# Kernel optimization log

Hardware: AMD Instinct MI355X
Metric: run time of the kernel (lower is better)

## Reference

```python
"""One layer of a bidirectional hybrid encoder trunk (Griffin-style parallel gated branches).

Inputs:
  x: (BATCH, SEQ, D_MODEL) float32 residual stream
  c: (BATCH, D_MODEL) float32 per-sequence conditioning vector
  per-layer parameters stacked on a leading DEPTH axis.
Output: (BATCH, SEQ, D_MODEL).

Token-mixing sub-layer: adaLN-modulated pre-RMSNorm -> one combined input projection whose
columns are split between (A) 2-D neighbourhood attention heads over the 64-wide token grid
with a learned 2-D relative-position bias and (B) differential-attention heads with ALiBi;
both use per-head QK RMS norm. Each branch is projected to D_MODEL, the two are merged by
per-channel sigmoid gates computed from the normalised input, then one output projection and
an adaLN gate on the residual. Channel-mixing sub-layer: adaLN-modulated pre-RMSNorm ->
gated MLP with a centred width-3 depthwise convolution over positions between the
up-projection and the GELU gate -> down-projection -> adaLN gate on the residual.
"""
import math
import jax
import jax.numpy as jnp
from jax import lax

D_MODEL = 1024
BATCH = 32
SEQ = 2048
DEPTH = 1

HEAD_DIM = 64
NA_HEADS = 8
NA_WIDTH = NA_HEADS * HEAD_DIM
DIFF_HEADS = 4
DIFF_QK_WIDTH = DIFF_HEADS * 2 * HEAD_DIM
DIFF_V_DIM = 2 * HEAD_DIM
DIFF_WIDTH = DIFF_HEADS * DIFF_V_DIM
IN_COLS = 3 * NA_WIDTH + 2 * DIFF_QK_WIDTH + DIFF_WIDTH
N_BRANCH = 2
GRID_W = 64
WIN_ROWS = 8
WIN_COLS = 16
Q_BLOCK = 128
D_FF = 2816
CONV_W = 3
N_MOD = 6
EPS = 1e-6


def rms_norm(x, gain):
    xf = x.astype(jnp.float32)
    y = xf * lax.rsqrt(jnp.mean(xf * xf, axis=-1, keepdims=True) + EPS)
    return (y * gain.astype(jnp.float32)).astype(x.dtype)


def alibi_slopes(n_heads):
    return jnp.asarray([2.0 ** (-8.0 * (h + 1) / n_heads) for h in range(n_heads)], dtype=jnp.float32)


def lambda_init_for(layer_idx):
    return 0.8 - 0.6 * math.exp(-0.3 * layer_idx)


def neighborhood_attention(q, k, v, rpb):
    """q, k, v: (B, S, H, Dh); rpb: (H, 2*WIN_ROWS-1, 2*WIN_COLS-1). Returns (B, S, H*Dh)."""
    b, s, h, dh = q.shape
    rows = s // GRID_W
    kr = min(WIN_ROWS, rows)
    kc = WIN_COLS
    qg = q.reshape(b, rows, GRID_W, h, dh)
    kg = k.reshape(b, rows, GRID_W, h, dh)
    vg = v.reshape(b, rows, GRID_W, h, dh)
    col = jnp.arange(GRID_W)
    col_idx = jnp.clip(col - kc // 2, 0, GRID_W - kc)[:, None] + jnp.arange(kc)[None, :]
    dc = col_idx - col[:, None] + (WIN_COLS - 1)
    r_idx = jnp.arange(rows)
    row_start = jnp.clip(r_idx - kr // 2, 0, rows - kr)
    scale = dh ** -0.5

    def one_row(args):
        q_row, r, r0 = args
        k_band = lax.dynamic_slice_in_dim(kg, r0, kr, axis=1)
        v_band = lax.dynamic_slice_in_dim(vg, r0, kr, axis=1)
        k_nb = k_band[:, :, col_idx]
        v_nb = v_band[:, :, col_idx]
        logits = jnp.einsum('bchd,brckhd->bhcrk', q_row, k_nb,
                            preferred_element_type=jnp.float32) * scale
        dr = r0 + jnp.arange(kr) - r + (WIN_ROWS - 1)
        bias = rpb[:, dr[None, :, None], dc[:, None, :]]
        logits = logits + bias.astype(jnp.float32)[None]
        p = jax.nn.softmax(logits.reshape(b, h, GRID_W, kr * kc), axis=-1)
        p = p.reshape(b, h, GRID_W, kr, kc).astype(v.dtype)
        return jnp.einsum('bhcrk,brckhd->bchd', p, v_nb)

    out = lax.map(one_row, (jnp.moveaxis(qg, 1, 0), r_idx, row_start))
    return jnp.moveaxis(out, 0, 1).reshape(b, s, h * dh)


def differential_attention(q, k, v, lam, lambda_init, subln_gain):
    """q, k: (B, S, H, 2, Dh); v: (B, S, H, 2*Dh). Bidirectional, ALiBi bias. Returns (B, S, H*2*Dh)."""
    b, s, h, _, dh = q.shape
    nb = s // Q_BLOCK
    slopes = alibi_slopes(h)
    pos = jnp.arange(s, dtype=jnp.float32)
    scale = dh ** -0.5
    qb = jnp.moveaxis(q.reshape(b, nb, Q_BLOCK, h, 2, dh), 1, 0)
    qpos = pos.reshape(nb, Q_BLOCK)

    def one_block(args):
        q_blk, tq = args
        logits = jnp.einsum('bqhcd,bkhcd->bhcqk', q_blk, k,
                            preferred_element_type=jnp.float32) * scale
        bias = -slopes[:, None, None] * jnp.abs(tq[:, None] - pos[None, :])
        p = jax.nn.softmax(logits + bias[None, :, None], axis=-1)
        a = p[:, :, 0] - lam * p[:, :, 1]
        return jnp.einsum('bhqk,bkhd->bqhd', a.astype(v.dtype), v)

    out = lax.map(one_block, (qb, qpos))
    out = jnp.moveaxis(out, 0, 1).reshape(b, s, h, -1)
    out = rms_norm(out, subln_gain) * (1.0 - lambda_init)
    return out.reshape(b, s, -1)


def depthwise_conv_centered(u, w, bias):
    """u: (B, S, C); w: (CONV_W, C); centred zero-padded depthwise conv over positions."""
    pad = CONV_W // 2
    s = u.shape[1]
    up = jnp.pad(u, ((0, 0), (pad, pad), (0, 0)))
    out = up[:, 0:s] * w[0]
    for i in range(1, CONV_W):
        out = out + up[:, i:i + s] * w[i]
    return out + bias


def setup_inputs(seed: int = 0) -> dict:
    key = jax.random.key(seed)
    ks = jax.random.split(key, 32)
    D = D_MODEL
    nrm = lambda k, shape, s: jax.random.normal(k, shape, dtype=jnp.float32) * s
    gain = lambda k, shape: 1.0 + nrm(k, shape, 0.02)
    return {
        "x": nrm(ks[0], (BATCH, SEQ, D), 1.0),
        "c": nrm(ks[1], (BATCH, D), 1.0),
        "ada_w": nrm(ks[2], (DEPTH, D, N_MOD * D), 0.5 * D ** -0.5),
        "ada_b": nrm(ks[3], (DEPTH, N_MOD * D), 0.02),
        "norm1_g": gain(ks[4], (DEPTH, D)),
        "w_in": nrm(ks[5], (DEPTH, D, IN_COLS), D ** -0.5),
        "na_q_g": gain(ks[6], (DEPTH, HEAD_DIM)),
        "na_k_g": gain(ks[7], (DEPTH, HEAD_DIM)),
        "na_rpb": nrm(ks[8], (DEPTH, NA_HEADS, 2 * WIN_ROWS - 1, 2 * WIN_COLS - 1), 0.1),
        "df_q_g": gain(ks[9], (DEPTH, HEAD_DIM)),
        "df_k_g": gain(ks[10], (DEPTH, HEAD_DIM)),
        "lam_q1": nrm(ks[11], (DEPTH, HEAD_DIM), 0.1),
        "lam_k1": nrm(ks[12], (DEPTH, HEAD_DIM), 0.1),
        "lam_q2": nrm(ks[13], (DEPTH, HEAD_DIM), 0.1),
        "lam_k2": nrm(ks[14], (DEPTH, HEAD_DIM), 0.1),
        "df_subln_g": gain(ks[15], (DEPTH, DIFF_V_DIM)),
        "w_na_proj": nrm(ks[16], (DEPTH, NA_WIDTH, D), NA_WIDTH ** -0.5),
        "w_df_proj": nrm(ks[17], (DEPTH, DIFF_WIDTH, D), DIFF_WIDTH ** -0.5),
        "w_gate": nrm(ks[18], (DEPTH, D, N_BRANCH * D), D ** -0.5),
        "b_gate": nrm(ks[19], (DEPTH, N_BRANCH * D), 0.02),
        "w_out": nrm(ks[20], (DEPTH, D, D), D ** -0.5),
        "norm2_g": gain(ks[21], (DEPTH, D)),
        "w_up": nrm(ks[22], (DEPTH, D, 2 * D_FF), D ** -0.5),
        "conv_w": nrm(ks[23], (DEPTH, CONV_W, 2 * D_FF), CONV_W ** -0.5),
        "conv_b": nrm(ks[24], (DEPTH, 2 * D_FF), 0.01),
        "w_down": nrm(ks[25], (DEPTH, D_FF, D), D_FF ** -0.5),
    }


def reference(x, c, ada_w, ada_b, norm1_g, w_in, na_q_g, na_k_g, na_rpb, df_q_g, df_k_g,
              lam_q1, lam_k1, lam_q2, lam_k2, df_subln_g, w_na_proj, w_df_proj, w_gate, b_gate,
              w_out, norm2_g, w_up, conv_w, conv_b, w_down):
    b, s, _ = x.shape
    splits = [NA_WIDTH, 2 * NA_WIDTH, 3 * NA_WIDTH, 3 * NA_WIDTH + DIFF_QK_WIDTH,
              3 * NA_WIDTH + 2 * DIFF_QK_WIDTH]
    c_act = jax.nn.silu(c)
    for l in range(DEPTH):
        lam_init = lambda_init_for(l)
        mod = (jnp.einsum('bd,de->be', c_act, ada_w[l]) + ada_b[l])[:, None, :]
        sh1, sc1, g1, sh2, sc2, g2 = jnp.split(mod, N_MOD, axis=-1)

        h = rms_norm(x, norm1_g[l]) * (1.0 + sc1) + sh1
        proj = jnp.einsum('bsd,de->bse', h, w_in[l])
        na_q, na_k, na_v, df_q, df_k, df_v = jnp.split(proj, splits, axis=-1)

        na_q = rms_norm(na_q.reshape(b, s, NA_HEADS, HEAD_DIM), na_q_g[l])
        na_k = rms_norm(na_k.reshape(b, s, NA_HEADS, HEAD_DIM), na_k_g[l])
        na_v = na_v.reshape(b, s, NA_HEADS, HEAD_DIM)
        y_na = neighborhood_attention(na_q, na_k, na_v, na_rpb[l])

        df_q = rms_norm(df_q.reshape(b, s, DIFF_HEADS, 2, HEAD_DIM), df_q_g[l])
        df_k = rms_norm(df_k.reshape(b, s, DIFF_HEADS, 2, HEAD_DIM), df_k_g[l])
        df_v = df_v.reshape(b, s, DIFF_HEADS, DIFF_V_DIM)
        lam = (jnp.exp(jnp.sum(lam_q1[l].astype(jnp.float32) * lam_k1[l].astype(jnp.float32)))
               - jnp.exp(jnp.sum(lam_q2[l].astype(jnp.float32) * lam_k2[l].astype(jnp.float32)))
               + lam_init)
        y_df = differential_attention(df_q, df_k, df_v, lam, lam_init, df_subln_g[l])

        ya = jnp.einsum('bse,ed->bsd', y_na, w_na_proj[l])
        yb = jnp.einsum('bse,ed->bsd', y_df, w_df_proj[l])
        gates = jax.nn.sigmoid(jnp.einsum('bsd,de->bse', h, w_gate[l]) + b_gate[l])
        ga, gb = jnp.split(gates, N_BRANCH, axis=-1)
        mixed = jnp.einsum('bsd,de->bse', ga * ya + gb * yb, w_out[l])
        x = x + g1 * mixed

        h2 = rms_norm(x, norm2_g[l]) * (1.0 + sc2) + sh2
        u = jnp.einsum('bsd,df->bsf', h2, w_up[l])
        u = depthwise_conv_centered(u, conv_w[l], conv_b[l])
        u_act, u_lin = jnp.split(u, 2, axis=-1)
        f = jnp.einsum('bsf,fd->bsd', jax.nn.gelu(u_act, approximate=False) * u_lin, w_down[l])
        x = x + g2 * f
    return x
```

## Files before the change

kernel.hip:

```cpp
#include <hip/hip_runtime.h>
#include <hip/hip_cooperative_groups.h>
#include <cstdio>
#include <cstdint>
namespace cg = cooperative_groups;
#ifndef PH_MASK
#define PH_MASK 0xff
#endif
#ifndef DUP_MASK
#define DUP_MASK 0
#endif

#define LAS __attribute__((address_space(3)))
typedef unsigned short bf16_t;
typedef short bf16x8 __attribute__((ext_vector_type(8)));
typedef float f32x4 __attribute__((ext_vector_type(4)));
typedef float f32x16 __attribute__((ext_vector_type(16)));
typedef float f32x2 __attribute__((ext_vector_type(2)));
typedef unsigned u32x4 __attribute__((ext_vector_type(4)));
typedef unsigned u32x2 __attribute__((ext_vector_type(2)));
typedef __bf16 bf16x2_t __attribute__((ext_vector_type(2)));

constexpr int M_TOK = 65536, DM = 1024, SEQ = 2048, NBATCH = 32, DFF = 2816, NUP = 5632, NMOD = 6144;
constexpr float EPS = 1e-6f, LOG2E = 1.4426950408889634f, QSCALE = 0.125f * 1.4426950408889634f;
constexpr int NWAVES = 8;
constexpr int LDS_BYTES = 131072 + 1024;

constexpr size_t MiB = 1u << 20;
constexpr size_t WS_MOD = 0;
constexpr size_t WS_BAR = 900 * 1024;
constexpr size_t WS_W1A = 1 * MiB;
constexpr size_t WS_WV = 9 * MiB;
constexpr size_t WS_WBR = 11 * MiB;
constexpr size_t WS_WOUT = 13 * MiB;
constexpr size_t WS_WUP = 15 * MiB;
constexpr size_t WS_WDN = 26 * MiB;
constexpr size_t WS_H = 32 * MiB + 4096;
constexpr size_t WS_QK = 161 * MiB;
constexpr size_t WS_GATES = 417 * MiB;
constexpr size_t WS_VT = 673 * MiB;
constexpr size_t WS_Y = 801 * MiB;
constexpr size_t WS_MIX = 161 * MiB;
constexpr size_t WS_ACT = 289 * MiB;
constexpr size_t WS_PARK = 929 * MiB;
constexpr size_t WS_H8 = 801 * MiB;
constexpr size_t WS_WG8 = 961 * MiB;
constexpr size_t WS_END = 963 * MiB;

struct Args {
    const float *x, *c, *ada_w, *ada_b, *norm1_g, *w_in, *na_q_g, *na_k_g, *na_rpb, *df_q_g, *df_k_g, *lam_q1, *lam_k1, *lam_q2, *lam_k2, *df_subln_g,
        *w_na_proj, *w_df_proj, *w_gate, *b_gate, *w_out, *norm2_g, *w_up, *conv_w, *conv_b, *w_down;
    float* out; unsigned char* ws;
};

__device__ __forceinline__ unsigned pk2(float lo, float hi) { f32x2 v = {lo, hi}; bf16x2_t b = __builtin_convertvector(v, bf16x2_t); return __builtin_bit_cast(unsigned, b); }
__device__ __forceinline__ float bf_lo(unsigned u) { return __uint_as_float(u << 16); }
__device__ __forceinline__ float bf_hi(unsigned u) { return __uint_as_float(u & 0xffff0000u); }
__device__ __forceinline__ float wave_sum(float v) {
#pragma unroll
    for (int o = 1; o < 64; o <<= 1) v += __shfl_xor(v, o);
    return v;
}
__device__ __forceinline__ f32x2 gelu_pk(f32x2 v) {
    const f32x2 av = __builtin_elementwise_abs(v), d = av * 0.2316418882f + 1.0f;
    f32x2 t; t.x = __builtin_amdgcn_rcpf(d.x); t.y = __builtin_amdgcn_rcpf(d.y);
    f32x2 q = t * 0.5307027145f + (-0.7265760135f); q = q * t + 0.7107068705f; q = q * t + (-0.142248368f); q = q * t + 0.127414796f; q = q * t;
    const f32x2 s = (v * v) * (-0.72134752044f);
    f32x2 e; e.x = __builtin_amdgcn_exp2f(s.x); e.y = __builtin_amdgcn_exp2f(s.y);
    const f32x2 m = v * (q * e), r = v - m;
    f32x2 o; o.x = v.x < 0.f ? m.x : r.x; o.y = v.y < 0.f ? m.y : r.y; return o;
}
__device__ __forceinline__ float dpp_rr1(float v) { return __int_as_float(__builtin_amdgcn_update_dpp(0, __float_as_int(v), 0x121, 0xF, 0xF, false)); }
__device__ __forceinline__ float dpp_rr15(float v) { return __int_as_float(__builtin_amdgcn_update_dpp(0, __float_as_int(v), 0x12F, 0xF, 0xF, false)); }
__device__ __forceinline__ float dpp_shr1(float old, float v) { return __int_as_float(__builtin_amdgcn_update_dpp(__float_as_int(old), __float_as_int(v), 0x111, 0xF, 0xF, false)); }
__device__ __forceinline__ float dpp_shl1(float old, float v) { return __int_as_float(__builtin_amdgcn_update_dpp(__float_as_int(old), __float_as_int(v), 0x101, 0xF, 0xF, false)); }
__device__ __forceinline__ float bperm(float v, int byteaddr) { return __int_as_float(__builtin_amdgcn_ds_bpermute(byteaddr, __float_as_int(v))); }
__device__ __forceinline__ float sigmoidf_(float x) { return __builtin_amdgcn_rcpf(1.0f + __builtin_amdgcn_exp2f(-x * LOG2E)); }

namespace pg8 {
constexpr int BM = 256, BK = 64, HALF = 128, HTB = HALF * BK * 2, STAGE_BYTES = 8 * HTB, NXCD = 8, WGM = 8;
__device__ __forceinline__ int lds_byte(int r, int c) { const int st = (r >> 4) * 2 + (c >> 5), rr = r & 15, cc = c & 31, ob = rr * 64 + cc * 2; return st * 1024 + (ob ^ (((ob >> 9) & 1) << 5)); }
__device__ __forceinline__ void stage_rc(int b, int& R, int& C) { const int st = b / 1024, sb = b % 1024, swz = sb ^ (((sb >> 9) & 1) << 5); R = (st >> 1) * 16 + swz / 64; C = (st & 1) * 32 + (swz % 64) / 2; }
__device__ __forceinline__ int perm32(int rho) { const int n = rho >> 4, i = rho & 15; return 8 * (i >> 2) + 4 * n + (i & 3); }

typedef int v8i_t __attribute__((ext_vector_type(8)));
typedef int v4i_t __attribute__((ext_vector_type(4)));
__device__ __forceinline__ v8i_t cat8(bf16x8 lo, bf16x8 hi) { const v4i_t a = __builtin_bit_cast(v4i_t, lo), b = __builtin_bit_cast(v4i_t, hi); return __builtin_shufflevector(a, b, 0, 1, 2, 3, 4, 5, 6, 7); }

struct Unit { int pm, pn, br; };

struct Sched {
    int nM, nN, nwg, G, c, pairs;
    const char* A; const char* B; unsigned a_tile, b_tile, a_br, b_br;
    __device__ __forceinline__ bool next(int i, Unit& u) const {
        int ii = i; u.br = 0; if (pairs == 0) { if (i >= nN || c >= nM) return false; u.pm = c; u.pn = i; return true; }
        if (pairs == 2) { ii = i >> 1; u.br = i & 1; }
        const long L = (long)ii * G + c; if (L >= nwg) return false;
        int wgid = (int)L; { const int q = nwg / NXCD, r = nwg % NXCD, xcd = wgid % NXCD, off = wgid / NXCD; wgid = (xcd < r ? xcd * (q + 1) : r * (q + 1) + (xcd - r) * q) + off; }
        const int nig = WGM * nN, gid = wgid / nig, fm = gid * WGM, gsz = (nM - fm) < WGM ? (nM - fm) : WGM;
        u.pm = fm + ((wgid % nig) % gsz); u.pn = (wgid % nig) / gsz; return true;
    }
    __device__ __forceinline__ const char* a_ptr(const Unit& u) const { return A + (size_t)u.pm * a_tile + (size_t)u.br * a_br; }
    __device__ __forceinline__ const char* b_ptr(const Unit& u) const { return B + (size_t)u.pn * b_tile + (size_t)u.br * b_br; }
};

struct Sched2 {
    int nM0, nN0, nwg0, nM1, nN1, nwg1, G, c;
    const char *A0, *B0, *A1, *B1; unsigned a_tile, b_tile;
    static __device__ __forceinline__ void map(int L, int nM, int nN, int nwg, Unit& u) {
        int wgid = L; { const int q = nwg / NXCD, r = nwg % NXCD, xcd = wgid % NXCD, off = wgid / NXCD; wgid = (xcd < r ? xcd * (q + 1) : r * (q + 1) + (xcd - r) * q) + off; }
        const int nig = WGM * nN, gid = wgid / nig, fm = gid * WGM, gsz = (nM - fm) < WGM ? (nM - fm) : WGM;
        u.pm = fm + ((wgid % nig) % gsz); u.pn = (wgid % nig) / gsz;
    }
    __device__ __forceinline__ bool next(int i, Unit& u) const {
        const long L = (long)i * G + c;
        if (L < nwg0) { u.br = 0; map((int)L, nM0, nN0, nwg0, u); return true; }
        if (L - nwg0 < nwg1) { u.br = 1; map((int)(L - nwg0), nM1, nN1, nwg1, u); return true; }
        return false;
    }
    __device__ __forceinline__ const char* a_ptr(const Unit& u) const { return (u.br ? A1 : A0) + (size_t)u.pm * a_tile; }
    __device__ __forceinline__ const char* b_ptr(const Unit& u) const { return (u.br ? B1 : B0) + (size_t)u.pn * b_tile; }
};

template <class Epi, bool STRIPS, bool FP8 = false, class SchedT = Sched>
__device__ __forceinline__ void gemm_phase(LAS unsigned char* lds, const int K, const int lda, const int ldb, const SchedT& S, const Epi& E) {
    int tid_ = threadIdx.x; asm volatile("" : "+v"(tid_));
    const int tid = tid_, wid = __builtin_amdgcn_readfirstlane(tid >> 6), lane = tid & 63, wr = wid >> 2, wc = wid & 3, fr = lane & 15, fq = lane >> 4;
    const int nt = K / BK;
    unsigned voffA, voffB;
    { int R, C; stage_rc(tid * 16, R, C); const int Rb = Epi::PERM ? ((R & ~31) + perm32(R & 31)) : R;
        const int Ra = R;
        voffA = (unsigned)(Ra * lda + C) * 2u; voffB = (unsigned)(Rb * ldb + C) * 2u; }
    const size_t pstep_voffA = (size_t)(STRIPS ? 62 : 64) * lda * 2, pstep_voffB = (size_t)64 * ldb * 2;
    const size_t kstep = (size_t)(BK * 2);
    const size_t hstepA = (size_t)(STRIPS ? 124 : 128) * lda * 2, hstepB = (size_t)HALF * ldb * 2;
    const unsigned ldsw = (unsigned)wid * 1024u;
    const int aoff = lds_byte(wr * 64 + fr, fq * 8), boff = lds_byte(wc * 32 + fr, fq * 8);
#define PG8_SA(b, h) (((b) * 2 + (h)) * HTB)
#define PG8_SB(b, h) ((4 + (b) * 2 + (h)) * HTB)
#define PG8_STAGE(bufoff, gbase, voff) do { _Pragma("unroll") for (int _i = 0; _i < 2; ++_i) \
        __builtin_amdgcn_global_load_lds((const unsigned*)((const char*)(gbase) + _i * pstep_##voff + (voff)), (LAS unsigned*)(lds + (bufoff) + ldsw + _i * 8192), 16, 0, 0); } while (0)
#define PG8_LDA(dst, b, h) do { _Pragma("unroll") for (int m = 0; m < 4; ++m) _Pragma("unroll") for (int k = 0; k < 2; ++k) dst[m][k] = *(const LAS bf16x8*)(lds + PG8_SA(b, h) + aoff + m * 2048 + k * 1024); } while (0)
#define PG8_LDB(dst, b, h) do { _Pragma("unroll") for (int n = 0; n < 2; ++n) _Pragma("unroll") for (int k = 0; k < 2; ++k) dst[n][k] = *(const LAS bf16x8*)(lds + PG8_SB(b, h) + boff + n * 2048 + k * 1024); } while (0)
#define PG8_MMA(ai, bj, At, Bt) do { __builtin_amdgcn_s_setprio(1); \
        if constexpr (FP8) {   \
            _Pragma("unroll") for (int m = 0; m < 4; ++m) _Pragma("unroll") for (int n = 0; n < 2; ++n) \
                acc[ai][bj][m][n] = __builtin_amdgcn_mfma_scale_f32_16x16x128_f8f6f4(cat8(Bt[n][0], Bt[n][1]), cat8(At[m][0], At[m][1]), acc[ai][bj][m][n], 0, 0, 0, 0, 0, 0);   \
        } else { \
            _Pragma("unroll") for (int m = 0; m < 4; ++m) _Pragma("unroll") for (int n = 0; n < 2; ++n) _Pragma("unroll") for (int k = 0; k < 2; ++k) \
                acc[ai][bj][m][n] = __builtin_amdgcn_mfma_f32_16x16x32_bf16(Bt[n][k], At[m][k], acc[ai][bj][m][n], 0, 0, 0); \
        } __builtin_amdgcn_s_setprio(0); } while (0)
#define PG8_WAIT_V(n) asm volatile("s_waitcnt vmcnt(" #n ")" ::: "memory")
#define PG8_WAIT_L(n) asm volatile("s_waitcnt lgkmcnt(" #n ")" ::: "memory")
#define PG8_BAR __builtin_amdgcn_s_barrier()
#define PG8_SCHED __builtin_amdgcn_sched_barrier(0)
    Unit cur, nxt; int ui = 0;
    if (!S.next(0, cur)) return;
    f32x4 acc[2][2][4][2];
#pragma unroll
    for (int a = 0; a < 2; ++a)
#pragma unroll
        for (int b = 0; b < 2; ++b)
#pragma unroll
            for (int m = 0; m < 4; ++m)
#pragma unroll
                for (int n = 0; n < 2; ++n) acc[a][b][m][n] = (f32x4){0.f, 0.f, 0.f, 0.f};
    bf16x8 At[4][2], B0[2][2], B1[2][2];
    const char* cA = S.a_ptr(cur); const char* cB = S.b_ptr(cur);
    PG8_STAGE(PG8_SB(0, 0), cB, voffB); PG8_STAGE(PG8_SB(0, 1), cB + hstepB, voffB); PG8_STAGE(PG8_SA(0, 0), cA, voffA); PG8_STAGE(PG8_SA(0, 1), cA + hstepA, voffA);
    if (wr == 1) PG8_BAR;
    PG8_WAIT_V(2); PG8_BAR;
    PG8_STAGE(PG8_SB(1, 0), cB + kstep, voffB); PG8_STAGE(PG8_SA(1, 0), cA + kstep, voffA); PG8_STAGE(PG8_SB(1, 1), cB + hstepB + kstep, voffB);
    PG8_WAIT_V(6); PG8_BAR;
    for (;;) {
        const bool has_next = S.next(ui + 1, nxt);
        const char* nA = has_next ? S.a_ptr(nxt) : cA; const char* nB = has_next ? S.b_ptr(nxt) : cB;
#pragma unroll 1
        for (int t = 0; t < nt; t += 2) {
            const bool last = (t == nt - 2);
            const char* a1 = cA + (size_t)(t + 1) * kstep;
            const char* a2 = last ? nA : cA + (size_t)(t + 2) * kstep; const char* b2 = last ? nB : cB + (size_t)(t + 2) * kstep;
            const char* a3 = a2 + kstep; const char* b3 = b2 + kstep;
            PG8_LDB(B0, 0, 0); PG8_LDB(B1, 0, 1); PG8_SCHED; PG8_LDA(At, 0, 0); PG8_STAGE(PG8_SA(1, 1), a1 + hstepA, voffA);
            PG8_WAIT_V(8); PG8_WAIT_L(0); PG8_BAR; PG8_MMA(0, 0, At, B0); PG8_MMA(0, 1, At, B1); PG8_BAR; PG8_SCHED;
            PG8_LDA(At, 0, 1); PG8_STAGE(PG8_SB(0, 0), b2, voffB); PG8_STAGE(PG8_SB(0, 1), b2 + hstepB, voffB); PG8_STAGE(PG8_SA(0, 0), a2, voffA);
            PG8_WAIT_V(8); PG8_WAIT_L(0); PG8_BAR; PG8_MMA(1, 0, At, B0); PG8_MMA(1, 1, At, B1); PG8_BAR; PG8_SCHED;
            PG8_LDB(B0, 1, 0); PG8_LDB(B1, 1, 1); PG8_SCHED; PG8_LDA(At, 1, 0); PG8_STAGE(PG8_SA(0, 1), a2 + hstepA, voffA);
            PG8_WAIT_V(8); PG8_WAIT_L(0); PG8_BAR; PG8_MMA(0, 0, At, B0); PG8_MMA(0, 1, At, B1); PG8_BAR; PG8_SCHED;
            PG8_LDA(At, 1, 1); PG8_STAGE(PG8_SB(1, 0), b3, voffB); PG8_STAGE(PG8_SB(1, 1), b3 + hstepB, voffB); PG8_STAGE(PG8_SA(1, 0), a3, voffA);
            PG8_WAIT_V(8); PG8_WAIT_L(0); PG8_BAR; PG8_MMA(1, 0, At, B0); PG8_MMA(1, 1, At, B1); PG8_BAR; PG8_SCHED;
        }
        if (wr == 0) PG8_BAR;
        { int te_ = threadIdx.x; asm volatile("" : "+v"(te_));
          E(acc, cur, wr, wc, te_ & 15, (te_ >> 4) & 3); }
        if (!has_next) break;
#pragma unroll
        for (int a = 0; a < 2; ++a)
#pragma unroll
            for (int b = 0; b < 2; ++b)
#pragma unroll
                for (int m = 0; m < 4; ++m)
#pragma unroll
                    for (int n = 0; n < 2; ++n) acc[a][b][m][n] = (f32x4){0.f, 0.f, 0.f, 0.f};
        cur = nxt; cA = nA; cB = nB; ++ui;
        if (wr == 1) PG8_BAR;
    }
    PG8_WAIT_V(0);
    PG8_BAR;
#undef PG8_SA
#undef PG8_SB
#undef PG8_STAGE
#undef PG8_LDA
#undef PG8_LDB
#undef PG8_MMA
#undef PG8_WAIT_V
#undef PG8_WAIT_L
#undef PG8_BAR
#undef PG8_SCHED
}

typedef const f32x4 (&AccRef)[2][2][4][2];

struct EpiG1a {
    static constexpr bool PERM = true;
    bf16_t* QK; bf16_t* GATES; const float* gtab; const float* b_gate;
    __device__ __forceinline__ void operator()(AccRef acc, const Unit& u, int wr, int wc, int fr, int fq) const {
        const int row0 = u.pm * BM + wr * 64 + fr;
        if (u.pn < 8) {
            const int region = u.pn >> 1; const float* g = gtab + region * 64;
            const float qs = (region == 0 || region == 2) ? QSCALE : 1.0f;
            const f32x4 gv00 = *(const f32x4*)(g + 8 * fq) * qs, gv01 = *(const f32x4*)(g + 8 * fq + 4) * qs, gv10 = *(const f32x4*)(g + 32 + 8 * fq) * qs, gv11 = *(const f32x4*)(g + 32 + 8 * fq + 4) * qs;
            const int col0 = u.pn * 256 + 64 * wc + 8 * fq;
#pragma unroll
            for (int ai = 0; ai < 2; ++ai)
#pragma unroll
                for (int m = 0; m < 4; ++m) {
                    float ss = 0.f;
#pragma unroll
                    for (int bj = 0; bj < 2; ++bj)
#pragma unroll
                        for (int n = 0; n < 2; ++n) { const f32x4 v = acc[ai][bj][m][n]; ss += (v[0] * v[0] + v[1] * v[1]) + (v[2] * v[2] + v[3] * v[3]); }
                    ss += __shfl_xor(ss, 16); ss += __shfl_xor(ss, 32);
                    const float rstd = rsqrtf(ss * (1.0f / 64.0f) + EPS);
                    bf16_t* rowp = QK + (size_t)(row0 + ai * HALF + m * 16) * 2048 + col0;
#pragma unroll
                    for (int bj = 0; bj < 2; ++bj) { const f32x4 v0 = acc[ai][bj][m][0] * rstd * (bj ? gv10 : gv00), v1 = acc[ai][bj][m][1] * rstd * (bj ? gv11 : gv01);
                        u32x4 w; w.x = pk2(v0[0], v0[1]); w.y = pk2(v0[2], v0[3]); w.z = pk2(v1[0], v1[1]); w.w = pk2(v1[2], v1[3]);
                        *(u32x4*)(rowp + 32 * bj) = w; }
                }
        } else {
            const int col0 = (u.pn - 8) * 256 + 64 * wc + 8 * fq;
            const f32x4 bv00 = *(const f32x4*)(b_gate + col0), bv01 = *(const f32x4*)(b_gate + col0 + 4), bv10 = *(const f32x4*)(b_gate + col0 + 32), bv11 = *(const f32x4*)(b_gate + col0 + 36);
#pragma unroll
            for (int ai = 0; ai < 2; ++ai)
#pragma unroll
                for (int m = 0; m < 4; ++m) { bf16_t* rowp = GATES + (size_t)(row0 + ai * HALF + m * 16) * 2048 + col0;
#pragma unroll
                    for (int bj = 0; bj < 2; ++bj) { const f32x4 v0 = acc[ai][bj][m][0] + (bj ? bv10 : bv00), v1 = acc[ai][bj][m][1] + (bj ? bv11 : bv01);
                        u32x4 w; w.x = pk2(sigmoidf_(v0[0]), sigmoidf_(v0[1])); w.y = pk2(sigmoidf_(v0[2]), sigmoidf_(v0[3]));
                        w.z = pk2(sigmoidf_(v1[0]), sigmoidf_(v1[1])); w.w = pk2(sigmoidf_(v1[2]), sigmoidf_(v1[3]));
                        *(u32x4*)(rowp + 32 * bj) = w; } }
        }
    }
};
struct EpiGate {
    static constexpr bool PERM = true;
    bf16_t* GATES; const float* b_gate;
    __device__ __forceinline__ void operator()(AccRef acc, const Unit& u, int wr, int wc, int fr_in, int fq_in) const {
        int fr = fr_in, fq = fq_in; asm volatile("" : "+v"(fr), "+v"(fq));
        const int row0 = u.pm * BM + wr * 64 + fr;
        const int col0 = u.pn * 256 + 64 * wc + 8 * fq;
#pragma unroll
        for (int ai = 0; ai < 2; ++ai)
#pragma unroll
            for (int m = 0; m < 4; ++m) { bf16_t* rowp = GATES + (size_t)(row0 + ai * HALF + m * 16) * 2048 + col0;
#pragma unroll
                for (int bj = 0; bj < 2; ++bj) { const f32x4 b0 = *(const f32x4*)(b_gate + col0 + 32 * bj), b1 = *(const f32x4*)(b_gate + col0 + 32 * bj + 4);
                    const f32x4 v0 = acc[ai][bj][m][0] * 0.03125f + b0, v1 = acc[ai][bj][m][1] * 0.03125f + b1;
                    u32x4 w; w.x = pk2(sigmoidf_(v0[0]), sigmoidf_(v0[1])); w.y = pk2(sigmoidf_(v0[2]), sigmoidf_(v0[3]));
                    w.z = pk2(sigmoidf_(v1[0]), sigmoidf_(v1[1])); w.w = pk2(sigmoidf_(v1[2]), sigmoidf_(v1[3]));
                    *(u32x4*)(rowp + 32 * bj) = w; } }
    }
};
struct EpiPlain {
    static constexpr bool PERM = true;
    bf16_t* O; size_t ldc;
    __device__ __forceinline__ void operator()(AccRef acc, const Unit& u, int wr, int wc, int fr, int fq) const {
        const int row0 = u.pm * BM + wr * 64 + fr, col0 = u.pn * BM + wc * 32 + 8 * fq;
#pragma unroll
        for (int ai = 0; ai < 2; ++ai)
#pragma unroll
            for (int m = 0; m < 4; ++m) { bf16_t* rowp = O + (size_t)(row0 + ai * HALF + m * 16) * ldc + col0;
#pragma unroll
                for (int bj = 0; bj < 2; ++bj) { const f32x4 v0 = acc[ai][bj][m][0], v1 = acc[ai][bj][m][1];
                    u32x4 w; w.x = pk2(v0[0], v0[1]); w.y = pk2(v0[2], v0[3]); w.z = pk2(v1[0], v1[1]); w.w = pk2(v1[2], v1[3]);
                    *(u32x4*)(rowp + bj * HALF) = w; } }
    }
};
struct EpiQKV {
    static constexpr bool PERM = true;
    EpiG1a e0; EpiPlain e1;
    __device__ __forceinline__ void operator()(AccRef acc, const Unit& u, int wr, int wc, int fr, int fq) const {
        if (u.br == 0) e0(acc, u, wr, wc, fr, fq); else e1(acc, u, wr, wc, fr, fq);
    }
};
struct EpiBranch {
    static constexpr bool PERM = true;
    bf16_t* MIX; const bf16_t* GATES;
    __device__ __forceinline__ void operator()(AccRef acc, const Unit& u, int wr, int wc, int fr, int fq) const {
        const int row0 = u.pm * BM + wr * 64 + fr, col0 = u.pn * BM + wc * 32 + 8 * fq;
#pragma unroll
        for (int ai = 0; ai < 2; ++ai)
#pragma unroll
            for (int m = 0; m < 4; ++m) { const size_t row = (size_t)(row0 + ai * HALF + m * 16);
#pragma unroll
                for (int bj = 0; bj < 2; ++bj) {
                    const u32x4 gw = *(const u32x4*)(GATES + row * 2048 + u.br * 1024 + col0 + bj * HALF);
                    const f32x4 a0 = acc[ai][bj][m][0], a1 = acc[ai][bj][m][1];
                    float r0 = a0[0] * bf_lo(gw.x), r1 = a0[1] * bf_hi(gw.x), r2 = a0[2] * bf_lo(gw.y), r3 = a0[3] * bf_hi(gw.y);
                    float r4 = a1[0] * bf_lo(gw.z), r5 = a1[1] * bf_hi(gw.z), r6 = a1[2] * bf_lo(gw.w), r7 = a1[3] * bf_hi(gw.w);
                    bf16_t* p = MIX + row * 1024 + col0 + bj * HALF;
                    if (u.br) { const u32x4 o = *(const u32x4*)p;
                        r0 += bf_lo(o.x); r1 += bf_hi(o.x); r2 += bf_lo(o.y); r3 += bf_hi(o.y); r4 += bf_lo(o.z); r5 += bf_hi(o.z); r6 += bf_lo(o.w); r7 += bf_hi(o.w); }
                    u32x4 w; w.x = pk2(r0, r1); w.y = pk2(r2, r3); w.z = pk2(r4, r5); w.w = pk2(r6, r7);
                    *(u32x4*)p = w; } }
    }
};
struct EpiRes {
    static constexpr bool PERM = false;
    const float* base; float* out; const float* gmod;
    __device__ __forceinline__ void operator()(AccRef acc, const Unit& u, int wr, int wc, int fr, int fq) const {
        const int row0 = u.pm * BM + wr * 64 + fr, col0 = u.pn * BM + wc * 32 + 4 * fq;
        const float* gm = gmod + (size_t)(u.pm >> 3) * NMOD + col0;
        f32x4 gv[2][2];
#pragma unroll
        for (int bj = 0; bj < 2; ++bj)
#pragma unroll
            for (int n = 0; n < 2; ++n) gv[bj][n] = *(const f32x4*)(gm + bj * HALF + n * 16);
#pragma unroll
        for (int ai = 0; ai < 2; ++ai)
#pragma unroll
            for (int m = 0; m < 4; ++m) { const size_t off = (size_t)(row0 + ai * HALF + m * 16) * DM + col0;
#pragma unroll
                for (int bj = 0; bj < 2; ++bj)
#pragma unroll
                    for (int n = 0; n < 2; ++n) { const f32x4 bs = *(const f32x4*)(base + off + bj * HALF + n * 16);
                        *(f32x4*)(out + off + bj * HALF + n * 16) = bs + gv[bj][n] * acc[ai][bj][m][n]; } }
    }
};
struct EpiUp {
    static constexpr bool PERM = true;
    bf16_t* ACT; const float* cw; const float* cb;
    __device__ __forceinline__ void operator()(AccRef acc, const Unit& u, int wr, int wc, int fr, int fq) const {
        const int lane = threadIdx.x & 63;
        const int srcL = ((lane & 48) | ((fr + 15) & 15)) * 4, srcR = ((lane & 48) | ((fr + 1) & 15)) * 4;
        const int fcol0 = u.pn * 128 + 32 * wc + 8 * fq;
#pragma unroll
        for (int n = 0; n < 2; ++n) {
            const int fc = fcol0 + 4 * n;
            const f32x4 wa0 = *(const f32x4*)(cw + fc), wa1 = *(const f32x4*)(cw + NUP + fc), wa2 = *(const f32x4*)(cw + 2 * NUP + fc), ba = *(const f32x4*)(cb + fc);
            const f32x4 wl0 = *(const f32x4*)(cw + DFF + fc), wl1 = *(const f32x4*)(cw + NUP + DFF + fc), wl2 = *(const f32x4*)(cw + 2 * NUP + DFF + fc), bl = *(const f32x4*)(cb + DFF + fc);
#pragma unroll
            for (int ai = 0; ai < 2; ++ai) {
                const int gb = u.pm * 248 + 62 * (2 * ai + wr) - 1;
#pragma unroll
                for (int m = 0; m < 4; ++m) {
                    int j = 16 * m + fr; asm volatile("" : "+v"(j));
                    const int grow = gb + j;
                    const bool hasL = (grow & 2047) != 0, hasR = (grow & 2047) != 2047;
                    f32x4 ua, ul;
                    const bool edge = __any(!(hasL && hasR));
#pragma unroll
                    for (int e = 0; e < 4; ++e) {
#pragma unroll
                        for (int bj = 0; bj < 2; ++bj) {
                            const float c = acc[ai][bj][m][n][e];
                            const float oldL = (m > 0) ? dpp_rr1(acc[ai][bj][m > 0 ? m - 1 : 0][n][e]) : 0.f;
                            const float oldR = (m < 3) ? dpp_rr15(acc[ai][bj][m < 3 ? m + 1 : 3][n][e]) : 0.f;
                            float Lv = dpp_shr1(oldL, c), Rv = dpp_shl1(oldR, c);
                            if (edge) { Lv = hasL ? Lv : 0.f; Rv = hasR ? Rv : 0.f; }
                            if (bj == 0) ua[e] = (ba[e] + wa1[e] * c) + (wa0[e] * Lv + wa2[e] * Rv);
                            else         ul[e] = (bl[e] + wl1[e] * c) + (wl0[e] * Lv + wl2[e] * Rv);
                        }
                    }
                    const f32x2 g0 = gelu_pk((f32x2){ua[0], ua[1]}), g1 = gelu_pk((f32x2){ua[2], ua[3]});
                    u32x2 w; w.x = pk2(g0.x * ul[0], g0.y * ul[1]); w.y = pk2(g1.x * ul[2], g1.y * ul[3]);
                    if (j >= 1 && j <= 62 && grow < M_TOK) *(u32x2*)(ACT + (size_t)grow * DFF + fc) = w;
                }
            }
        }
    }
};
}

#define LDS_WAIT() asm volatile("s_waitcnt lgkmcnt(0)" ::: "memory")
__device__ __forceinline__ void transpose_item(const float* W, int Nsrc, int k0, int srccol, bf16_t* WT, int Kdst, int dstrow, LAS float* scr, int lane) {
    f32x4 ld_[8];
#pragma unroll
    for (int i = 0; i < 8; ++i) ld_[i] = *(const f32x4*)(W + (size_t)(k0 + (lane >> 3) + 8 * i) * Nsrc + srccol + 4 * (lane & 7));
#pragma unroll
    for (int i = 0; i < 8; ++i) { LAS float* d_ = scr + ((lane >> 3) + 8 * i) * 33 + 4 * (lane & 7); d_[0] = ld_[i][0]; d_[1] = ld_[i][1]; d_[2] = ld_[i][2]; d_[3] = ld_[i][3]; }
    LDS_WAIT(); asm volatile("" ::: "memory");
    const int c = lane & 7;
#pragma unroll
    for (int j = 0; j < 4; ++j) { const int n = (lane >> 3) + 8 * j; const LAS float* s = scr + (8 * c) * 33 + n;
        u32x4 o; o.x = pk2(s[0 * 33], s[1 * 33]); o.y = pk2(s[2 * 33], s[3 * 33]); o.z = pk2(s[4 * 33], s[5 * 33]); o.w = pk2(s[6 * 33], s[7 * 33]);
        *(u32x4*)(WT + (size_t)(dstrow + n) * Kdst + k0 + 8 * c) = o; }
    LDS_WAIT(); asm volatile("" ::: "memory");
}
__device__ __forceinline__ unsigned pk4_fp8(float a, float b, float c, float d) { int p = __builtin_amdgcn_cvt_pk_fp8_f32(a, b, 0, false); p = __builtin_amdgcn_cvt_pk_fp8_f32(c, d, p, true); return (unsigned)p; }
__device__ __forceinline__ void transpose_item_fp8(const float* W, int Nsrc, int k0, int srccol, unsigned char* WT8, int Kdst, int dstrow, float scale, LAS float* scr, int lane) {
    f32x4 ld_[8];
#pragma unroll
    for (int i = 0; i < 8; ++i) ld_[i] = *(const f32x4*)(W + (size_t)(k0 + (lane >> 3) + 8 * i) * Nsrc + srccol + 4 * (lane & 7));
#pragma unroll
    for (int i = 0; i < 8; ++i) { LAS float* d_ = scr + ((lane >> 3) + 8 * i) * 33 + 4 * (lane & 7); d_[0] = ld_[i][0] * scale; d_[1] = ld_[i][1] * scale; d_[2] = ld_[i][2] * scale; d_[3] = ld_[i][3] * scale; }
    LDS_WAIT(); asm volatile("" ::: "memory");
    const int c = lane & 7;
#pragma unroll
    for (int j = 0; j < 4; ++j) { const int n = (lane >> 3) + 8 * j; const LAS float* s = scr + (8 * c) * 33 + n;
        u32x2 o; o.x = pk4_fp8(s[0 * 33], s[1 * 33], s[2 * 33], s[3 * 33]); o.y = pk4_fp8(s[4 * 33], s[5 * 33], s[6 * 33], s[7 * 33]);
        *(u32x2*)(WT8 + (size_t)(dstrow + n) * Kdst + k0 + 8 * c) = o; }
    LDS_WAIT(); asm volatile("" ::: "memory");
}
__device__ __forceinline__ void mod_item(const Args& a, float* mod, int nb, int kc, LAS float* scr, int lane) {
    const int n0 = nb * 64, k0 = kc * 64;
#pragma unroll 4
    for (int b = 0; b < 32; ++b) { const float v = a.c[b * DM + k0 + lane]; scr[lane * 32 + b] = v * sigmoidf_(v); }
    LDS_WAIT(); asm volatile("" ::: "memory");
    float acc[32];
#pragma unroll
    for (int b = 0; b < 32; ++b) acc[b] = 0.f;
#pragma unroll 4
    for (int k = 0; k < 64; ++k) {
        const float w = a.ada_w[(size_t)(k0 + k) * NMOD + n0 + lane];
#pragma unroll
        for (int b4 = 0; b4 < 8; ++b4) { const f32x4 cv = *(const LAS f32x4*)(scr + k * 32 + 4 * b4);
            acc[4 * b4 + 0] += cv[0] * w; acc[4 * b4 + 1] += cv[1] * w; acc[4 * b4 + 2] += cv[2] * w; acc[4 * b4 + 3] += cv[3] * w; }
    }
    const float bias = (kc == 0) ? a.ada_b[n0 + lane] : 0.f;
#pragma unroll
    for (int b = 0; b < 32; ++b) atomicAdd(mod + (size_t)b * NMOD + n0 + lane, acc[b] + bias);
    LDS_WAIT(); asm volatile("" ::: "memory");
}
template <bool WITH_FP8 = false> __device__ __forceinline__ void norm_rows(const float* X, const float* gain, const float* mod, int sh_off, int sc_off, bf16_t* Hout, int gw, int NGW, int lane, int mbeg = 0, int mend = M_TOK, unsigned char* H8out = nullptr) {
    for (int m0 = mbeg + 2 * gw; m0 < mend; m0 += 2 * NGW) {
        f32x4 v[2][4]; float ss[2];
#pragma unroll
        for (int q = 0; q < 2; ++q) { const f32x4* xr = (const f32x4*)(X + (size_t)(m0 + q) * DM) + lane;
#pragma unroll
            for (int j = 0; j < 4; ++j) v[q][j] = xr[64 * j]; }
#pragma unroll
        for (int q = 0; q < 2; ++q) { float s_ = 0.f;
#pragma unroll
            for (int j = 0; j < 4; ++j) s_ += (v[q][j][0] * v[q][j][0] + v[q][j][1] * v[q][j][1]) + (v[q][j][2] * v[q][j][2] + v[q][j][3] * v[q][j][3]);
            ss[q] = rsqrtf(wave_sum(s_) * (1.0f / DM) + EPS); }
        const float* mb = mod + (size_t)(m0 >> 11) * NMOD;
#pragma unroll
        for (int j = 0; j < 4; ++j) { const int col = 4 * lane + 256 * j;
            const f32x4 g = *(const f32x4*)(gain + col), sc = *(const f32x4*)(mb + sc_off + col) + 1.0f, sh = *(const f32x4*)(mb + sh_off + col);
            const f32x4 gs = g * sc;
#pragma unroll
            for (int q = 0; q < 2; ++q) { const f32x4 y = v[q][j] * ss[q] * gs + sh;
                u32x2 w; w.x = pk2(y[0], y[1]); w.y = pk2(y[2], y[3]); ((u32x2*)(Hout + (size_t)(m0 + q) * DM) + lane)[64 * j] = w;
                if constexpr (WITH_FP8) ((unsigned*)(H8out + (size_t)(m0 + q) * DM) + lane)[64 * j] = pk4_fp8(y[0], y[1], y[2], y[3]); } }
    }
}

__device__ __forceinline__ bf16x8 ld16(const bf16_t* p) { return *(const bf16x8*)p; }
__device__ __forceinline__ bf16x8 pack8(float a0, float a1, float a2, float a3, float a4, float a5, float a6, float a7) {
    u32x4 w; w.x = pk2(a0, a1); w.y = pk2(a2, a3); w.z = pk2(a4, a5); w.w = pk2(a6, a7); return __builtin_bit_cast(bf16x8, w);
}
__device__ __forceinline__ void na_unit(const bf16_t* QK, const bf16_t* VT, const float* rpb, bf16_t* Y, int b, int h, int r, int cgp, int lane) {
    const int fr = lane & 15, fq = lane >> 4;
    int r0 = r - 4; r0 = r0 < 0 ? 0 : (r0 > 24 ? 24 : r0);
    const int c0 = 16 * cgp, w0 = (cgp == 0) ? 0 : (cgp == 1) ? 8 : (cgp == 2) ? 24 : 32;
    const int tokb = b * SEQ;
    const int qrow = tokb + r * 64 + c0 + fr;
    bf16x8 qf[2];
#pragma unroll
    for (int ks = 0; ks < 2; ++ks) qf[ks] = ld16(QK + (size_t)qrow * 2048 + h * 64 + 32 * ks + 8 * fq);
    f32x4 s[8][2];
#pragma unroll
    for (int i = 0; i < 8; ++i)
#pragma unroll
        for (int t = 0; t < 2; ++t) {
            const int kcolA = w0 + 8 * (fr >> 2) + 4 * t + (fr & 3);
            const bf16_t* kp = QK + (size_t)(tokb + (r0 + i) * 64 + kcolA) * 2048 + 512 + h * 64 + 8 * fq;
            const bf16x8 a0 = ld16(kp), a1 = ld16(kp + 32);
            f32x4 acc = {0.f, 0.f, 0.f, 0.f};
            acc = __builtin_amdgcn_mfma_f32_16x16x32_bf16(a0, qf[0], acc, 0, 0, 0);
            acc = __builtin_amdgcn_mfma_f32_16x16x32_bf16(a1, qf[1], acc, 0, 0, 0);
            s[i][t] = acc;
        }
    const int qc = c0 + fr; int cs = qc - 8; cs = cs < 0 ? 0 : (cs > 48 ? 48 : cs);
    float mx = -1e30f;
#pragma unroll
    for (int i = 0; i < 8; ++i) {
        const float* bp = rpb + (size_t)(h * 15 + (r0 + i - r + 7)) * 31;
#pragma unroll
        for (int t = 0; t < 2; ++t)
#pragma unroll
            for (int j = 0; j < 4; ++j) {
                const int kcol = w0 + 8 * fq + 4 * t + j;
                const bool valid = (kcol >= cs) && (kcol < cs + 16);
                int dc = kcol - qc + 15; dc = dc < 0 ? 0 : (dc > 30 ? 30 : dc);
                const float v = valid ? (s[i][t][j] + bp[dc] * LOG2E) : -1e30f;
                s[i][t][j] = v; mx = fmaxf(mx, v);
            }
    }
    mx = fmaxf(mx, __shfl_xor(mx, 16)); mx = fmaxf(mx, __shfl_xor(mx, 32));
    float sum = 0.f;
#pragma unroll
    for (int i = 0; i < 8; ++i)
#pragma unroll
        for (int t = 0; t < 2; ++t)
#pragma unroll
            for (int j = 0; j < 4; ++j) { const float p = __builtin_amdgcn_exp2f(s[i][t][j] - mx); s[i][t][j] = p; sum += p; }
    sum += __shfl_xor(sum, 16); sum += __shfl_xor(sum, 32);
    const float inv = 1.0f / sum;
    f32x4 o[4];
#pragma unroll
    for (int dt = 0; dt < 4; ++dt) o[dt] = (f32x4){0.f, 0.f, 0.f, 0.f};
#pragma unroll
    for (int i = 0; i < 8; ++i) {
        const bf16x8 pb = pack8(s[i][0][0], s[i][0][1], s[i][0][2], s[i][0][3], s[i][1][0], s[i][1][1], s[i][1][2], s[i][1][3]);
        const bf16_t* vp = VT + (size_t)(h * 64 + fr) * M_TOK + tokb + (r0 + i) * 64 + w0 + 8 * fq;
#pragma unroll
        for (int dt = 0; dt < 4; ++dt) { const bf16x8 va = ld16(vp + (size_t)(16 * dt) * M_TOK);
            o[dt] = __builtin_amdgcn_mfma_f32_16x16x32_bf16(va, pb, o[dt], 0, 0, 0); }
    }
    bf16_t* yp = Y + (size_t)qrow * 1024 + h * 64 + 4 * fq;
#pragma unroll
    for (int dt = 0; dt < 4; ++dt) { u32x2 w; w.x = pk2(o[dt][0] * inv, o[dt][1] * inv); w.y = pk2(o[dt][2] * inv, o[dt][3] * inv); *(u32x2*)(yp + 16 * dt) = w; }
}

__device__ __forceinline__ void df_unit(const bf16_t* QK, const bf16_t* VT, const float* subg, bf16_t* Y, int b, int h, int qb, float lam, LAS float* park, int lane) {
    const int r32 = lane & 31, hi = lane >> 5;
    const int q0 = qb * 32, tokb = b * SEQ;
    const float slope2 = __builtin_amdgcn_exp2f(-2.0f * (float)(h + 1)) * LOG2E;
    const int phi = (r32 & 19) | ((r32 & 4) << 1) | ((r32 & 8) >> 1);
    f32x16 O[4];
#pragma unroll 1
    for (int c = 0; c < 2; ++c) {
        bf16x8 qf[4];
#pragma unroll
        for (int d0 = 0; d0 < 4; ++d0) qf[d0] = ld16(QK + (size_t)(tokb + q0 + r32) * 2048 + 1024 + h * 128 + c * 64 + 16 * d0 + 8 * hi);
#pragma unroll
        for (int d = 0; d < 4; ++d)
#pragma unroll
            for (int r = 0; r < 16; ++r) O[d][r] = 0.f;
        float mrun = -1e30f, l = 0.f;
        const bf16_t* kbase = QK + (size_t)(tokb + phi) * 2048 + 1536 + h * 128 + c * 64 + 8 * hi;
        const bf16_t* vbase = VT + (size_t)(512 + h * 128 + r32) * M_TOK + tokb + 8 * hi;
#pragma unroll 1
        for (int kt = 0; kt < SEQ / 64; ++kt) {
            const int kv0 = kt * 64;
            f32x16 S[2];
#pragma unroll
            for (int sub = 0; sub < 2; ++sub) {
#pragma unroll
                for (int r = 0; r < 16; ++r) S[sub][r] = 0.f;
#pragma unroll
                for (int d0 = 0; d0 < 4; ++d0) { const bf16x8 kf = ld16(kbase + (size_t)(kv0 + 32 * sub) * 2048 + 16 * d0);
                    S[sub] = __builtin_amdgcn_mfma_f32_32x32x16_bf16(kf, qf[d0], S[sub], 0, 0, 0); }
            }
            const float base = (float)(kv0 + 8 * hi - q0 - r32);
            float mx = -1e30f;
#pragma unroll
            for (int sub = 0; sub < 2; ++sub)
#pragma unroll
                for (int r = 0; r < 16; ++r) { const float t = base + (float)(32 * sub + (r & 7) + 16 * (r >> 3));
                    const float v = S[sub][r] - slope2 * fabsf(t); S[sub][r] = v; mx = fmaxf(mx, v); }
            mx = fmaxf(mx, __shfl_xor(mx, 32));
            const float mnew = fmaxf(mrun, mx), alpha = __builtin_amdgcn_exp2f(mrun - mnew); mrun = mnew;
            float rs = 0.f;
#pragma unroll
            for (int sub = 0; sub < 2; ++sub)
#pragma unroll
                for (int r = 0; r < 16; ++r) { const float p = __builtin_amdgcn_exp2f(S[sub][r] - mnew); S[sub][r] = p; rs += p; }
            l = l * alpha + rs;
#pragma unroll
            for (int d = 0; d < 4; ++d)
#pragma unroll
                for (int r = 0; r < 16; ++r) O[d][r] *= alpha;
            bf16x8 pb[2][2];
#pragma unroll
            for (int sub = 0; sub < 2; ++sub)
#pragma unroll
                for (int sl = 0; sl < 2; ++sl) pb[sub][sl] = pack8(S[sub][8 * sl + 0], S[sub][8 * sl + 1], S[sub][8 * sl + 2], S[sub][8 * sl + 3], S[sub][8 * sl + 4], S[sub][8 * sl + 5], S[sub][8 * sl + 6], S[sub][8 * sl + 7]);
#pragma unroll
            for (int d = 0; d < 4; ++d) {
                if (d == 2) __builtin_amdgcn_sched_barrier(0);
#pragma unroll
                for (int sub = 0; sub < 2; ++sub)
#pragma unroll
                    for (int sl = 0; sl < 2; ++sl) { const bf16x8 va = ld16(vbase + (size_t)(32 * d) * M_TOK + kv0 + 32 * sub + 16 * sl);
                        O[d] = __builtin_amdgcn_mfma_f32_32x32x16_bf16(va, pb[sub][sl], O[d], 0, 0, 0); }
            }
        }
        l += __shfl_xor(l, 32);
        const float inv = 1.0f / l;
        if (c == 0) {
#pragma unroll
            for (int d = 0; d < 4; ++d)
#pragma unroll
                for (int r = 0; r < 16; ++r) park[(d * 16 + r) * 64 + lane] = O[d][r] * inv;
        } else {
            LDS_WAIT();
            float ss = 0.f;
#pragma unroll
            for (int d = 0; d < 4; ++d)
#pragma unroll
                for (int r = 0; r < 16; ++r) { const float v = park[(d * 16 + r) * 64 + lane] - lam * (O[d][r] * inv); O[d][r] = v; ss += v * v; }
            ss += __shfl_xor(ss, 32);
            const float rstd = rsqrtf(ss * (1.0f / 128.0f) + EPS) * 0.8f;
            bf16_t* yp = Y + (size_t)(tokb + q0 + r32) * 1024 + 512 + h * 128 + 4 * hi;
#pragma unroll
            for (int d = 0; d < 4; ++d)
#pragma unroll
                for (int g = 0; g < 4; ++g) { const int dcol = 32 * d + 8 * g + 4 * hi; const f32x4 sg = *(const f32x4*)(subg + dcol);
                    u32x2 w; w.x = pk2(O[d][4 * g + 0] * rstd * sg[0], O[d][4 * g + 1] * rstd * sg[1]); w.y = pk2(O[d][4 * g + 2] * rstd * sg[2], O[d][4 * g + 3] * rstd * sg[3]);
                    *(u32x2*)(yp + 32 * d + 8 * g) = w; }
            LDS_WAIT();
        }
    }
}


constexpr int DF_STAGE = 24576, DF_NST = 3;
#define DF_WAIT_V(n) asm volatile("s_waitcnt vmcnt(" #n ")" ::: "memory")
__device__ __forceinline__ void df_block(LAS unsigned char* lds, const bf16_t* QK, const bf16_t* VT, const float* subg, const float* gtab, bf16_t* Y, float* parkg, float lam, int G, int vcu, int wave, int lane) {
    const int r32 = lane & 31, hi = lane >> 5;
    const int phi = (r32 & 19) | ((r32 & 4) << 1) | ((r32 & 8) >> 1);
    float Bst;
    { float gq = fabsf(gtab[128 + lane]), gk = fabsf(gtab[192 + lane]);
#pragma unroll
      for (int o = 1; o < 64; o <<= 1) { gq = fmaxf(gq, __shfl_xor(gq, o)); gk = fmaxf(gk, __shfl_xor(gk, o)); }
      Bst = 11.6f * gq * gk + 0.5f; }
    const int prow = 8 * wave + (lane >> 3), pc = lane & 7;
    const size_t ksrc = (size_t)prow * 2048 + (size_t)((pc ^ ((prow >> 1) & 7)) * 8);
    const size_t vsrc0 = (size_t)prow * M_TOK + (size_t)((pc ^ ((prow >> 1) & 7)) * 8);
    const size_t vsrc1 = (size_t)(prow + 64) * M_TOK + (size_t)((pc ^ (((prow + 64) >> 1) & 7)) * 8);
    const int kx = (phi >> 1) & 7, vx = (r32 >> 1) & 7;
    const int koff0 = phi * 128 + ((hi ^ kx) * 16), voff0 = 8192 + r32 * 128 + ((hi ^ vx) * 16);
    float* park = parkg + (size_t)(vcu * NWAVES + wave) * 4096;
    for (int u = vcu; u < NBATCH * 4 * 8 * ((DUP_MASK & 8) ? 2 : 1); u += G) {
        const int up_ = u & 255, qblk = up_ & 7, b = up_ >> 3, h = ((u >> 8) + up_) & 3;
        const int tokb = b * SEQ, q0w = qblk * 256 + wave * 32;
        const float slope2 = __builtin_amdgcn_exp2f(-2.0f * (float)(h + 1)) * LOG2E;
        const bf16_t* Kg = QK + (size_t)tokb * 2048 + 1536 + h * 128;
        const bf16_t* Vg = VT + (size_t)(512 + h * 128) * M_TOK + tokb;
        const int kvmix = q0w & ~63;
        const float tqf = (float)(8 * hi - q0w - r32);
// ... 433 lines not shown
```

Measured before the change: 3.110 ms.

## Carry branch accumulator across units by pre-scaling with gate ratio, skipping MIX round-trip

In the branch-merge GEMM, the first-branch unit no longer writes ga*ya to the MIX buffer. Instead it rescales its accumulator by ga/gb and skips zeroing, so the second branch's MMAs accumulate on top. The epilogue then multiplies the sum by gb once and stores it. This removes a full bf16 write and re-read of the mixed activation. It relies on the second branch of the same tile being scheduled right after the first. It also divides by a bf16 sigmoid gate through a fast reciprocal, which adds rounding error and can blow up when gb is very small.

```diff
diff --git a/kernel.hip b/kernel.hip
--- a/kernel.hip
+++ b/kernel.hip
@@ -193,6 +193,7 @@
         { int te_ = threadIdx.x; asm volatile("" : "+v"(te_));
           E(acc, cur, wr, wc, te_ & 15, (te_ >> 4) & 3); }
         if (!has_next) break;
+        if (!(Epi::CARRY && cur.br == 0)) {
 #pragma unroll
         for (int a = 0; a < 2; ++a)
 #pragma unroll
@@ -201,6 +202,7 @@
                 for (int m = 0; m < 4; ++m)
 #pragma unroll
                     for (int n = 0; n < 2; ++n) acc[a][b][m][n] = (f32x4){0.f, 0.f, 0.f, 0.f};
+        }
         cur = nxt; cA = nA; cB = nB; ++ui;
         if (wr == 1) PG8_BAR;
     }
@@ -221,7 +223,7 @@
 typedef const f32x4 (&AccRef)[2][2][4][2];
 
 struct EpiG1a {
-    static constexpr bool PERM = true;
+    static constexpr bool PERM = true, CARRY = false;
     bf16_t* QK; bf16_t* GATES; const float* gtab; const float* b_gate;
     __device__ __forceinline__ void operator()(AccRef acc, const Unit& u, int wr, int wc, int fr, int fq) const {
         const int row0 = u.pm * BM + wr * 64 + fr;
@@ -263,7 +265,7 @@
     }
 };
 struct EpiGate {
-    static constexpr bool PERM = true;
+    static constexpr bool PERM = true, CARRY = false;
     bf16_t* GATES; const float* b_gate;
     __device__ __forceinline__ void operator()(AccRef acc, const Unit& u, int wr, int wc, int fr_in, int fq_in) const {
         int fr = fr_in, fq = fq_in; asm volatile("" : "+v"(fr), "+v"(fq));
@@ -282,7 +284,7 @@
     }
 };
 struct EpiPlain {
-    static constexpr bool PERM = true;
+    static constexpr bool PERM = true, CARRY = false;
     bf16_t* O; size_t ldc;
     __device__ __forceinline__ void operator()(AccRef acc, const Unit& u, int wr, int wc, int fr, int fq) const {
         const int row0 = u.pm * BM + wr * 64 + fr, col0 = u.pn * BM + wc * 32 + 8 * fq;
@@ -297,16 +299,16 @@
     }
 };
 struct EpiQKV {
-    static constexpr bool PERM = true;
+    static constexpr bool PERM = true, CARRY = false;
     EpiG1a e0; EpiPlain e1;
     __device__ __forceinline__ void operator()(AccRef acc, const Unit& u, int wr, int wc, int fr, int fq) const {
         if (u.br == 0) e0(acc, u, wr, wc, fr, fq); else e1(acc, u, wr, wc, fr, fq);
     }
 };
 struct EpiBranch {
-    static constexpr bool PERM = true;
+    static constexpr bool PERM = true, CARRY = true;
     bf16_t* MIX; const bf16_t* GATES;
-    __device__ __forceinline__ void operator()(AccRef acc, const Unit& u, int wr, int wc, int fr, int fq) const {
+    __device__ __forceinline__ void operator()(f32x4 (&acc)[2][2][4][2], const Unit& u, int wr, int wc, int fr, int fq) const {
         const int row0 = u.pm * BM + wr * 64 + fr, col0 = u.pn * BM + wc * 32 + 8 * fq;
 #pragma unroll
         for (int ai = 0; ai < 2; ++ai)
@@ -314,19 +316,25 @@
             for (int m = 0; m < 4; ++m) { const size_t row = (size_t)(row0 + ai * HALF + m * 16);
 #pragma unroll
                 for (int bj = 0; bj < 2; ++bj) {
-                    const u32x4 gw = *(const u32x4*)(GATES + row * 2048 + u.br * 1024 + col0 + bj * HALF);
-                    const f32x4 a0 = acc[ai][bj][m][0], a1 = acc[ai][bj][m][1];
-                    float r0 = a0[0] * bf_lo(gw.x), r1 = a0[1] * bf_hi(gw.x), r2 = a0[2] * bf_lo(gw.y), r3 = a0[3] * bf_hi(gw.y);
-                    float r4 = a1[0] * bf_lo(gw.z), r5 = a1[1] * bf_hi(gw.z), r6 = a1[2] * bf_lo(gw.w), r7 = a1[3] * bf_hi(gw.w);
-                    bf16_t* p = MIX + row * 1024 + col0 + bj * HALF;
-                    if (u.br) { const u32x4 o = *(const u32x4*)p;
-                        r0 += bf_lo(o.x); r1 += bf_hi(o.x); r2 += bf_lo(o.y); r3 += bf_hi(o.y); r4 += bf_lo(o.z); r5 += bf_hi(o.z); r6 += bf_lo(o.w); r7 += bf_hi(o.w); }
-                    u32x4 w; w.x = pk2(r0, r1); w.y = pk2(r2, r3); w.z = pk2(r4, r5); w.w = pk2(r6, r7);
-                    *(u32x4*)p = w; } }
+                    const u32x4 gb = *(const u32x4*)(GATES + row * 2048 + 1024 + col0 + bj * HALF);
+                    if (u.br == 0) {
+                        const u32x4 ga = *(const u32x4*)(GATES + row * 2048 + col0 + bj * HALF);
+                        f32x4& a0 = acc[ai][bj][m][0]; f32x4& a1 = acc[ai][bj][m][1];
+                        a0[0] *= bf_lo(ga.x) * __builtin_amdgcn_rcpf(bf_lo(gb.x)); a0[1] *= bf_hi(ga.x) * __builtin_amdgcn_rcpf(bf_hi(gb.x));
+                        a0[2] *= bf_lo(ga.y) * __builtin_amdgcn_rcpf(bf_lo(gb.y)); a0[3] *= bf_hi(ga.y) * __builtin_amdgcn_rcpf(bf_hi(gb.y));
+                        a1[0] *= bf_lo(ga.z) * __builtin_amdgcn_rcpf(bf_lo(gb.z)); a1[1] *= bf_hi(ga.z) * __builtin_amdgcn_rcpf(bf_hi(gb.z));
+                        a1[2] *= bf_lo(ga.w) * __builtin_amdgcn_rcpf(bf_lo(gb.w)); a1[3] *= bf_hi(ga.w) * __builtin_amdgcn_rcpf(bf_hi(gb.w));
+                    } else {
+                        const f32x4 a0 = acc[ai][bj][m][0], a1 = acc[ai][bj][m][1];
+                        u32x4 w; w.x = pk2(a0[0] * bf_lo(gb.x), a0[1] * bf_hi(gb.x)); w.y = pk2(a0[2] * bf_lo(gb.y), a0[3] * bf_hi(gb.y));
+                        w.z = pk2(a1[0] * bf_lo(gb.z), a1[1] * bf_hi(gb.z)); w.w = pk2(a1[2] * bf_lo(gb.w), a1[3] * bf_hi(gb.w));
+                        *(u32x4*)(MIX + row * 1024 + col0 + bj * HALF) = w;
+                    }
+                } }
     }
 };
 struct EpiRes {
-    static constexpr bool PERM = false;
+    static constexpr bool PERM = false, CARRY = false;
     const float* base; float* out; const float* gmod;
     __device__ __forceinline__ void operator()(AccRef acc, const Unit& u, int wr, int wc, int fr, int fq) const {
         const int row0 = u.pm * BM + wr * 64 + fr, col0 = u.pn * BM + wc * 32 + 4 * fq;
@@ -348,7 +356,7 @@
     }
 };
 struct EpiUp {
-    static constexpr bool PERM = true;
+    static constexpr bool PERM = true, CARRY = false;
     bf16_t* ACT; const float* cw; const float* cb;
     __device__ __forceinline__ void operator()(AccRef acc, const Unit& u, int wr, int wc, int fr, int fq) const {
         const int lane = threadIdx.x & 63;
```

Measured after the change: 3.064 ms. No clear change (-1.5%).
